# Performance work log

Measured on AMD Instinct MI355X. Metric: run time of the kernel, lower is better.

Reference implementation:

```python
"""One post-norm (DeepNorm) hybrid decoder layer: a macaron pair of half-step SwiGLU FFNs
surrounding a Griffin-style gated merge of three parallel token mixers.

Branches, all reading the same post-normalised residual stream and fed by one combined
input projection:
  A. multi-head latent attention (low-rank compressed q and kv, decoupled shared rotary key)
  B. forgetting attention (FoX): causal softmax with a data-dependent cumulative log-forget bias
  C. cross-attention into BATCH x 256 memory tokens

Inputs:  x (BATCH, SEQ, D_MODEL) f32, mem (BATCH, 256, D_MODEL) f32, positions (BATCH, SEQ) int32,
         per-layer parameters stacked along a leading DEPTH axis.
Output:  (BATCH, SEQ, D_MODEL)
"""
import jax, jax.numpy as jnp
from jax import lax
import numpy as np

D_MODEL = 1024
BATCH = 4
SEQ = 8192
DEPTH = 1

MEM_LEN = 256
MLA_HEADS = 8
MLA_NOPE_DIM = 64
MLA_ROPE_DIM = 32
MLA_V_DIM = 64
MLA_Q_LORA = 384
MLA_KV_LORA = 256
FOX_HEADS = 8
FOX_HEAD_DIM = 64
MEM_HEADS = 4
MEM_HEAD_DIM = 128
N_BRANCHES = 3
D_FF = 2816
BLOCK_Q = 128
ROPE_THETA = 10000.0
LN_EPS = 1e-5
RMS_EPS = 1e-6
DEEPNORM_ALPHA = (2.0 * DEPTH) ** 0.25
DEEPNORM_BETA = (8.0 * DEPTH) ** -0.25
MLA_W = MLA_HEADS * MLA_V_DIM
FOX_W = FOX_HEADS * FOX_HEAD_DIM
MEM_W = MEM_HEADS * MEM_HEAD_DIM
IN_COLS = MLA_Q_LORA + MLA_KV_LORA + MLA_ROPE_DIM + 3 * FOX_W + FOX_HEADS + MEM_W + N_BRANCHES * D_MODEL


def layer_norm(x, g, b):
    xf = x.astype(jnp.float32)
    mu = jnp.mean(xf, axis=-1, keepdims=True)
    var = jnp.mean(jnp.square(xf - mu), axis=-1, keepdims=True)
    y = (xf - mu) * lax.rsqrt(var + LN_EPS)
    return (y * g.astype(jnp.float32) + b.astype(jnp.float32)).astype(x.dtype)


def rms_norm(x, g):
    xf = x.astype(jnp.float32)
    y = xf * lax.rsqrt(jnp.mean(jnp.square(xf), axis=-1, keepdims=True) + RMS_EPS)
    return (y * g.astype(jnp.float32)).astype(x.dtype)


def apply_rope(x, positions):
    half = x.shape[-1] // 2
    inv_freq = ROPE_THETA ** (-jnp.arange(half, dtype=jnp.float32) / half)
    ang = positions.astype(jnp.float32)[..., None] * inv_freq
    cos = jnp.cos(ang)[:, :, None, :].astype(x.dtype)
    sin = jnp.sin(ang)[:, :, None, :].astype(x.dtype)
    x1, x2 = x[..., :half], x[..., half:]
    return jnp.concatenate([x1 * cos - x2 * sin, x2 * cos + x1 * sin], axis=-1)


def swiglu_ffn(x, w_in, w_down):
    a, b = jnp.split(x @ w_in, 2, axis=-1)
    return (jax.nn.silu(a) * b) @ w_down


def causal_block_attention(q, k, v, scale, fcum=None):
    """Causal softmax attention swept over BLOCK_Q-query blocks.
    q, k: (B, H, S, Dk); v: (B, H, S, Dv); fcum: optional (B, H, S) float32 cumulative
    log forget gates F, adding F[t] - F[s] = sum_{s<j<=t} log f_j to logit[t, s]."""
    b, h, s, dk = q.shape
    dv = v.shape[-1]
    nb = s // BLOCK_Q
    q_blocks = q.reshape(b, h, nb, BLOCK_Q, dk).transpose(2, 0, 1, 3, 4)
    key_pos = jnp.arange(s)
    xs = (jnp.arange(nb), q_blocks)
    if fcum is not None:
        xs = xs + (fcum.reshape(b, h, nb, BLOCK_Q).transpose(2, 0, 1, 3),)

    def attend_block(blk):
        i, q_i = blk[0], blk[1]
        logits = jnp.einsum('bhqd,bhkd->bhqk', q_i, k, preferred_element_type=jnp.float32) * scale
        if fcum is not None:
            logits = logits + (blk[2][..., :, None] - fcum[..., None, :])
        q_pos = i * BLOCK_Q + jnp.arange(BLOCK_Q)
        causal = key_pos[None, :] <= q_pos[:, None]
        logits = jnp.where(causal, logits, -jnp.inf)
        p = jax.nn.softmax(logits, axis=-1)
        return jnp.einsum('bhqk,bhkd->bhqd', p.astype(v.dtype), v)

    out = lax.map(attend_block, xs)
    return out.transpose(1, 2, 0, 3, 4).reshape(b, h, s, dv)


def hybrid_mixer(h, mem, positions, w_in, b_gate, mla_q_norm, mla_w_uq, mla_kv_norm, mla_w_ukv,
                 fox_b_f, mem_w_kv, w_br_mla, w_br_fox, w_br_mem, w_out):
    B, S, _ = h.shape
    sizes = (MLA_Q_LORA, MLA_KV_LORA, MLA_ROPE_DIM, FOX_W, FOX_W, FOX_W, FOX_HEADS, MEM_W)
    splits = np.cumsum(sizes).tolist()
    proj = h @ w_in
    c_q, c_kv, k_pe, fq, fk, fv, f_logit, mq, gates = jnp.split(proj, splits, axis=-1)

    q = (rms_norm(c_q, mla_q_norm) @ mla_w_uq).reshape(B, S, MLA_HEADS, MLA_NOPE_DIM + MLA_ROPE_DIM)
    q = jnp.concatenate([q[..., :MLA_NOPE_DIM], apply_rope(q[..., MLA_NOPE_DIM:], positions)], axis=-1)
    kv = (rms_norm(c_kv, mla_kv_norm) @ mla_w_ukv).reshape(B, S, MLA_HEADS, MLA_NOPE_DIM + MLA_V_DIM)
    k_nope, v_mla = kv[..., :MLA_NOPE_DIM], kv[..., MLA_NOPE_DIM:]
    k_rope = apply_rope(k_pe[:, :, None, :], positions)
    k = jnp.concatenate([k_nope, jnp.broadcast_to(k_rope, (B, S, MLA_HEADS, MLA_ROPE_DIM))], axis=-1)
    o_mla = causal_block_attention(q.transpose(0, 2, 1, 3), k.transpose(0, 2, 1, 3),
                                   v_mla.transpose(0, 2, 1, 3),
                                   (MLA_NOPE_DIM + MLA_ROPE_DIM) ** -0.5)
    o_mla = o_mla.transpose(0, 2, 1, 3).reshape(B, S, MLA_W)

    log_f = jax.nn.log_sigmoid((f_logit + fox_b_f).astype(jnp.float32))
    fcum = jnp.cumsum(log_f, axis=1).transpose(0, 2, 1)
    to_heads = lambda t: t.reshape(B, S, FOX_HEADS, FOX_HEAD_DIM).transpose(0, 2, 1, 3)
    o_fox = causal_block_attention(to_heads(fq), to_heads(fk), to_heads(fv),
                                   FOX_HEAD_DIM ** -0.5, fcum)
    o_fox = o_fox.transpose(0, 2, 1, 3).reshape(B, S, FOX_W)

    mk, mv = jnp.split(mem @ mem_w_kv, 2, axis=-1)
    mk = mk.reshape(B, MEM_LEN, MEM_HEADS, MEM_HEAD_DIM)
    mv = mv.reshape(B, MEM_LEN, MEM_HEADS, MEM_HEAD_DIM)
    mqh = mq.reshape(B, S, MEM_HEADS, MEM_HEAD_DIM)
    m_logits = jnp.einsum('bshd,bmhd->bhsm', mqh, mk, preferred_element_type=jnp.float32) * MEM_HEAD_DIM ** -0.5
    m_p = jax.nn.softmax(m_logits, axis=-1).astype(mv.dtype)
    o_mem = jnp.einsum('bhsm,bmhd->bshd', m_p, mv).reshape(B, S, MEM_W)

    g = jax.nn.sigmoid(gates + b_gate).reshape(B, S, N_BRANCHES, D_MODEL)
    merged = (g[:, :, 0] * (o_mla @ w_br_mla)
              + g[:, :, 1] * (o_fox @ w_br_fox)
              + g[:, :, 2] * (o_mem @ w_br_mem))
    return merged @ w_out


def setup_inputs(seed: int = 0) -> dict:
    key = jax.random.key(seed)
    ks = jax.random.split(key, 32)
    L = DEPTH

    def nrm(k, shape, scale):
        return jax.random.normal(k, shape, jnp.float32) * scale

    x = nrm(ks[0], (BATCH, SEQ, D_MODEL), 1.0)
    mem = nrm(ks[1], (BATCH, MEM_LEN, D_MODEL), 1.0)
    start = jax.random.randint(ks[2], (BATCH, 1), 0, 1024, dtype=jnp.int32)
    positions = (start + jnp.arange(SEQ, dtype=jnp.int32)[None, :]).astype(jnp.int32)
    return {
        "x": x,
        "mem": mem,
        "positions": positions,
        "ln1_g": 1.0 + nrm(ks[3], (L, D_MODEL), 0.02),
        "ln1_b": nrm(ks[4], (L, D_MODEL), 0.02),
        "ffn1_w_in": nrm(ks[5], (L, D_MODEL, 2 * D_FF), D_MODEL ** -0.5),
        "ffn1_w_down": nrm(ks[6], (L, D_FF, D_MODEL), D_FF ** -0.5 * DEEPNORM_BETA),
        "w_in": nrm(ks[7], (L, D_MODEL, IN_COLS), D_MODEL ** -0.5),
        "b_gate": nrm(ks[8], (L, N_BRANCHES * D_MODEL), 0.01),
        "mla_q_norm": 1.0 + nrm(ks[9], (L, MLA_Q_LORA), 0.02),
        "mla_w_uq": nrm(ks[10], (L, MLA_Q_LORA, MLA_HEADS * (MLA_NOPE_DIM + MLA_ROPE_DIM)), MLA_Q_LORA ** -0.5),
        "mla_kv_norm": 1.0 + nrm(ks[11], (L, MLA_KV_LORA), 0.02),
        "mla_w_ukv": nrm(ks[12], (L, MLA_KV_LORA, MLA_HEADS * (MLA_NOPE_DIM + MLA_V_DIM)), MLA_KV_LORA ** -0.5),
        "fox_b_f": 2.0 + nrm(ks[13], (L, FOX_HEADS), 0.5),
        "mem_w_kv": nrm(ks[14], (L, D_MODEL, 2 * MEM_W), D_MODEL ** -0.5),
        "w_br_mla": nrm(ks[15], (L, MLA_W, D_MODEL), MLA_W ** -0.5),
        "w_br_fox": nrm(ks[16], (L, FOX_W, D_MODEL), FOX_W ** -0.5),
        "w_br_mem": nrm(ks[17], (L, MEM_W, D_MODEL), MEM_W ** -0.5),
        "w_out": nrm(ks[18], (L, D_MODEL, D_MODEL), D_MODEL ** -0.5 * DEEPNORM_BETA),
        "ln2_g": 1.0 + nrm(ks[19], (L, D_MODEL), 0.02),
        "ln2_b": nrm(ks[20], (L, D_MODEL), 0.02),
        "ffn2_w_in": nrm(ks[21], (L, D_MODEL, 2 * D_FF), D_MODEL ** -0.5),
        "ffn2_w_down": nrm(ks[22], (L, D_FF, D_MODEL), D_FF ** -0.5 * DEEPNORM_BETA),
        "ln3_g": 1.0 + nrm(ks[23], (L, D_MODEL), 0.02),
        "ln3_b": nrm(ks[24], (L, D_MODEL), 0.02),
    }


def reference(x, mem, positions, ln1_g, ln1_b, ffn1_w_in, ffn1_w_down, w_in, b_gate,
              mla_q_norm, mla_w_uq, mla_kv_norm, mla_w_ukv, fox_b_f, mem_w_kv,
              w_br_mla, w_br_fox, w_br_mem, w_out, ln2_g, ln2_b,
              ffn2_w_in, ffn2_w_down, ln3_g, ln3_b):
    for l in range(DEPTH):
        x = layer_norm(DEEPNORM_ALPHA * x + 0.5 * swiglu_ffn(x, ffn1_w_in[l], ffn1_w_down[l]),
                       ln1_g[l], ln1_b[l])
        mix = hybrid_mixer(x, mem, positions, w_in[l], b_gate[l], mla_q_norm[l], mla_w_uq[l],
                           mla_kv_norm[l], mla_w_ukv[l], fox_b_f[l], mem_w_kv[l],
                           w_br_mla[l], w_br_fox[l], w_br_mem[l], w_out[l])
        x = layer_norm(DEEPNORM_ALPHA * x + mix, ln2_g[l], ln2_b[l])
        x = layer_norm(DEEPNORM_ALPHA * x + 0.5 * swiglu_ffn(x, ffn2_w_in[l], ffn2_w_down[l]),
                       ln3_g[l], ln3_b[l])
    return x
```

## Files before the change

### kernel.hip

```cpp
#include <hip/hip_runtime.h>
#include <hip/hip_cooperative_groups.h>
#include <cstdio>
#include <cstdint>
#include <cmath>
namespace cg = cooperative_groups;
namespace pg8 {
#define PG8_LAS __attribute__((address_space(3)))
typedef unsigned short bf16_t;
typedef short bf16x8 __attribute__((ext_vector_type(8)));
typedef float f32x4 __attribute__((ext_vector_type(4)));
typedef unsigned u32x4 __attribute__((ext_vector_type(4)));
constexpr int BM = 256, BK = 64, HALF = 128, HTB = HALF * BK * 2  , STAGE_BYTES = 8 * HTB, NXCD = 8, WGM = 8;

__host__ __device__ __forceinline__ int lds_byte(int r, int c) { const int st = (r >> 4) * 2 + (c >> 5), rr = r & 15, cc = c & 31, ob = rr * 64 + cc * 2; return st * 1024 + (ob ^ (((ob >> 9) & 1) << 5)); }
__host__ __device__ __forceinline__ void stage_rc(int b, int& R, int& C) { const int st = b / 1024, sb = b % 1024, swz = sb ^ (((sb >> 9) & 1) << 5); R = (st >> 1) * 16 + swz / 64; C = (st & 1) * 32 + (swz % 64) / 2; }
__host__ __device__ __forceinline__ int perm32(int rho) { const int n = rho >> 4, i = rho & 15; return 8 * (i >> 2) + 4 * n + (i & 3); }

struct Unit { int pm, pn, am, bn, seg; };
struct Gemm { const bf16_t* A; const bf16_t* Bt; int M, N, K; };

struct StaticOrder {
    int nM, nN, nwg, G, c;
    __host__ __device__ void init(int M, int N, int G_, int c_) { nM = M / BM; nN = N / BM; nwg = nM * nN; G = G_; c = c_; }
    __host__ __device__ bool next(int i, Unit& u) const {
// ... 188 lines not shown
    bf16_t *G, *FQ, *FK, *FV, *MQ, *CQ, *CKV; float* SIDE; const float* bgate;
    __device__ __forceinline__ void operator()(f32x4 (&acc)[2][2][4][2], const Unit& u, int wr, int wc, int fr, int fq) const {
        const int row0 = u.pm * BM + wr * 64 + fr, pn = u.pn;
#pragma unroll
        for (int bj = 0; bj < 2; ++bj) {
            const int col = pn * BM + bj * HALF + wc * 32 + 8 * fq;
            bf16_t* base; int ld, dcol; float sc = 1.f; bool gate = false;
            if (pn < 12) { base = G; ld = 3072; dcol = col; gate = true; }
            else if (pn < 14) { const int c = col - 3072; base = FQ; ld = 768; dcol = (c >> 6) * 96 + (c & 63); sc = 0.125f * LOG2E; }
            else if (pn < 16) { const int c = col - 3584; base = FK; ld = 640; dcol = (c >> 6) * 80 + (c & 63); }
            else if (pn < 18) { base = FV; ld = 512; dcol = col - 4096; }
            else if (pn < 20) { base = MQ; ld = 768; dcol = col - 4608; sc = 0.08838834764831845f * LOG2E; }
            else { const int bc = col - 5120;
                if (bc < 384) { base = CQ; ld = 384; dcol = bc; } else if (bc < 640) { base = CKV; ld = 256; dcol = bc - 384; } else { base = nullptr; ld = 0; dcol = bc; } }
            f32x4 b0 = (f32x4){0.f, 0.f, 0.f, 0.f}, b1 = b0;
            if (gate) { b0 = *(const f32x4*)(bgate + col); b1 = *(const f32x4*)(bgate + col + 4); }
            const bool side = (pn == 22) && (bj == 1) && (wc == 0 || (wc == 1 && fq == 0));
#pragma unroll
            for (int ai = 0; ai < 2; ++ai)
#pragma unroll
                for (int m = 0; m < 4; ++m) { const size_t row = (size_t)(row0 + ai * HALF + m * 16);
                    f32x4 v0 = acc[ai][bj][m][0], v1 = acc[ai][bj][m][1];
                    if (gate) {
#pragma unroll
                        for (int i = 0; i < 4; ++i) { v0[i] = sigm(v0[i] + b0[i]); v1[i] = sigm(v1[i] + b1[i]); } }
                    else { v0 = v0 * sc; v1 = v1 * sc; }
                    if (base) *(u32x4*)(base + row * ld + dcol) = pack8(v0, v1);
                    if (side) { float* sp = SIDE + row * 40 + (dcol - 640); *(f32x4*)sp = v0; *(f32x4*)(sp + 4) = v1; } }
        }
    }
};
struct EpiKvup {
    static constexpr bool PERM = true; static __device__ __forceinline__ bool keep(const Unit&) { return false; }
    bf16_t* KN; bf16_t* VM;
    __device__ __forceinline__ void operator()(f32x4 (&acc)[2][2][4][2], const Unit& u, int wr, int wc, int fr, int fq) const {
        const int row0 = u.pm * BM + wr * 64 + fr; bf16_t* base = ((wc < 2) ? KN : VM) + (2 * u.pn) * 64 + (wc & 1) * 32 + 8 * fq;
#pragma unroll
        for (int ai = 0; ai < 2; ++ai)
#pragma unroll
            for (int m = 0; m < 4; ++m) { bf16_t* rowp = base + (size_t)(row0 + ai * HALF + m * 16) * 512;
#pragma unroll
                for (int bj = 0; bj < 2; ++bj) *(u32x4*)(rowp + bj * 64) = pack8(acc[ai][bj][m][0], acc[ai][bj][m][1]); }
    }
};
struct EpiBranch {
    static constexpr bool PERM = true; static __device__ __forceinline__ bool keep(const Unit& u) { return u.seg < 2; }
    const bf16_t* G; bf16_t* MG;
    __device__ __forceinline__ void operator()(f32x4 (&acc)[2][2][4][2], const Unit& u, int wr, int wc, int fr, int fq) const {
        const int row0 = u.pm * BM + wr * 64 + fr, col0 = u.pn * BM + wc * 32 + 8 * fq, seg = u.seg;
#pragma unroll
        for (int ai = 0; ai < 2; ++ai)
#pragma unroll
            for (int m = 0; m < 4; ++m) { const size_t row = (size_t)(row0 + ai * HALF + m * 16);
#pragma unroll
                for (int bj = 0; bj < 2; ++bj) { const int col = col0 + bj * HALF;
                    f32x4 ga0, ga1; unpack8(*(const u32x4*)(G + row * 3072 + seg * 1024 + col), ga0, ga1);
                    if (seg < 2) { f32x4 gb0, gb1; unpack8(*(const u32x4*)(G + row * 3072 + (seg + 1) * 1024 + col), gb0, gb1);
#pragma unroll
                        for (int i = 0; i < 4; ++i) { acc[ai][bj][m][0][i] *= fmaxf(ga0[i], 1e-30f) / fmaxf(gb0[i], 1e-30f); acc[ai][bj][m][1][i] *= fmaxf(ga1[i], 1e-30f) / fmaxf(gb1[i], 1e-30f); } }
                    else { f32x4 v0, v1;
#pragma unroll
                        for (int i = 0; i < 4; ++i) { v0[i] = acc[ai][bj][m][0][i] * fmaxf(ga0[i], 1e-30f); v1[i] = acc[ai][bj][m][1][i] * fmaxf(ga1[i], 1e-30f); }
                        *(u32x4*)(MG + row * 1024 + col) = pack8(v0, v1); } } }
    }
};
}

namespace att {
using pg8::bf16_t;
typedef short bf16x8 __attribute__((ext_vector_type(8)));
typedef short s16x4 __attribute__((ext_vector_type(4)));
typedef float f32x16 __attribute__((ext_vector_type(16)));
typedef unsigned u32x4 __attribute__((ext_vector_type(4)));
typedef unsigned u32x2 __attribute__((ext_vector_type(2)));
typedef float f32x4 __attribute__((ext_vector_type(4)));
#define ATT_LAS __attribute__((address_space(3)))
struct Args {
    const bf16_t* Q; int qp;
    const bf16_t* KA; int kap;
    const bf16_t* KB; int kbp;
    const bf16_t* V; int vp;
    bf16_t* O; int op;
    const float* RC; const float* RSN;
};
__device__ __forceinline__ unsigned cvtpk(float lo, float hi) { unsigned r; asm volatile("v_cvt_pk_bf16_f32 %0, %1, %2" : "=v"(r) : "v"(lo), "v"(hi)); return r; }
__device__ __forceinline__ s16x4 vtr(const ATT_LAS unsigned char* p) { return __builtin_bit_cast(s16x4, __builtin_amdgcn_ds_read_tr16_b64_v4i16((ATT_LAS s16x4*)p)); }

template <int DKC, int DVB, bool CAUSAL, bool ROPE, int RG>
__device__ __forceinline__ void attn_unit(const Args a, long qrow0, long krow0, int q0, int NT, ATT_LAS unsigned char* lds) {
    int tid_ = threadIdx.x; asm volatile("" : "+v"(tid_));
    const int tid = tid_, lane = tid & 63, r32 = lane & 31, hi = lane >> 5;
    const int wid = __builtin_amdgcn_readfirstlane(tid >> 6);
    constexpr int KSLOT = DKC * 2048, VSLOT = DVB * 4096, NKC = 2 * DKC, KL = (NKC + 7) / 8, VL = (DVB * 4 + 7) / 8;
    ATT_LAS unsigned char* Kb = lds; ATT_LAS unsigned char* Vb = lds + 2 * KSLOT;
    const int wrow = wid * 32 * RG;
    bf16x8 qr[RG][DKC];
#pragma unroll
    for (int g = 0; g < RG; ++g) {
        const bf16_t* qrow = a.Q + (size_t)(qrow0 + wrow + g * 32 + r32) * a.qp + hi * 8;
#pragma unroll
        for (int c = 0; c < DKC; ++c) qr[g][c] = *(const bf16x8*)(qrow + c * 16);
        if constexpr (ROPE) {
            const size_t trow = (size_t)(qrow0 + wrow + g * 32 + r32) * 16 + 8 * hi;
            const f32x4 c0 = *(const f32x4*)(a.RC + trow), c1 = *(const f32x4*)(a.RC + trow + 4), s0 = *(const f32x4*)(a.RSN + trow), s1 = *(const f32x4*)(a.RSN + trow + 4);
            bf16x8 x1 = qr[g][4], x2 = qr[g][5];
#pragma unroll
            for (int j = 0; j < 8; ++j) { const float cc = j < 4 ? c0[j & 3] : c1[j & 3], ss = j < 4 ? s0[j & 3] : s1[j & 3];
                const float a1 = __uint_as_float((unsigned)(unsigned short)x1[j] << 16), a2 = __uint_as_float((unsigned)(unsigned short)x2[j] << 16);
                const float r1 = a1 * cc - a2 * ss, r2 = a2 * cc + a1 * ss;
                x1[j] = (short)(cvtpk(r1, 0.f) & 0xffffu); x2[j] = (short)(cvtpk(r2, 0.f) & 0xffffu); }
            qr[g][4] = x1; qr[g][5] = x2;
        }
    }
#define ATT_DMA(t, buf) do { const size_t kr_ = (size_t)(krow0 + 64 * (t)); \
    _Pragma("unroll") for (int j = 0; j < KL; ++j) { const int c8 = wid + 8 * j; if (c8 < NKC) { \
        const bf16_t* src = (c8 < 8) ? (a.KA + (kr_ + lane) * a.kap + c8 * 8) : (a.KB + (kr_ + lane) * a.kbp + (c8 - 8) * 8); \
        __builtin_amdgcn_global_load_lds((const unsigned*)src, (ATT_LAS unsigned*)(Kb + (buf) * KSLOT + c8 * 1024), 16, 0, 0); } } \
    _Pragma("unroll") for (int j = 0; j < VL; ++j) { const int pc = wid + 8 * j; if (pc < DVB * 4) { \
        __builtin_amdgcn_global_load_lds((const unsigned*)(a.V + (kr_ + 16 * (pc & 3) + (lane >> 2)) * a.vp + 32 * (pc >> 2) + (lane & 3) * 8), (ATT_LAS unsigned*)(Vb + (buf) * VSLOT + pc * 1024), 16, 0, 0); } } } while (0)
    ATT_DMA(0, 0);
    asm volatile("s_waitcnt vmcnt(0)" ::: "memory");
    __syncthreads();
    f32x16 o[RG][DVB];
    float mrun[RG], lrun[RG];
#pragma unroll
    for (int g = 0; g < RG; ++g) { mrun[g] = -1e30f; lrun[g] = 0.f;
#pragma unroll
        for (int d = 0; d < DVB; ++d)
#pragma unroll
            for (int r = 0; r < 16; ++r) o[g][d][r] = 0.f; }
    const int koff = hi * 1024 + r32 * 16;
    const int voff = ((lane >> 4) & 1) * 32 + (lane & 3) * 8 + (4 * hi + ((lane & 15) >> 2)) * 64;
    const int qw0 = q0 + wrow;
    for (int t = 0; t < NT; ++t) {
        const int buf = t & 1;
        if (t + 1 < NT) ATT_DMA(t + 1, buf ^ 1);
        const bool active = !CAUSAL || (64 * t <= qw0 + 32 * RG - 1);
        if (active) {
            f32x16 s0[RG], s1[RG];
#pragma unroll
            for (int g = 0; g < RG; ++g)
#pragma unroll
                for (int r = 0; r < 16; ++r) { s0[g][r] = 0.f; s1[g][r] = 0.f; }
            const ATT_LAS unsigned char* kp = Kb + buf * KSLOT + koff;
#pragma unroll
            for (int c = 0; c < DKC; ++c) {
                const bf16x8 k0 = *(const ATT_LAS bf16x8*)(kp + c * 2048), k1 = *(const ATT_LAS bf16x8*)(kp + c * 2048 + 512);
#pragma unroll
                for (int g = 0; g < RG; ++g) {
                    s0[g] = __builtin_amdgcn_mfma_f32_32x32x16_bf16(k0, qr[g][c], s0[g], 0, 0, 0);
                    s1[g] = __builtin_amdgcn_mfma_f32_32x32x16_bf16(k1, qr[g][c], s1[g], 0, 0, 0);
                }
            }
            u32x4 pw[RG][4];
#pragma unroll
            for (int g = 0; g < RG; ++g) {
                if (CAUSAL && (64 * t + 63 > qw0 + 32 * g)) {
                    const int kb = 64 * t + 4 * hi, qpos = qw0 + 32 * g + r32;
#pragma unroll
                    for (int r = 0; r < 16; ++r) { const int kv = kb + (r & 3) + 8 * (r >> 2); if (kv > qpos) s0[g][r] = -INFINITY; if (kv + 32 > qpos) s1[g][r] = -INFINITY; }
                }
                float rm = __builtin_fmaxf(s0[g][0], s1[g][0]);
#pragma unroll
                for (int r = 1; r < 16; ++r) rm = __builtin_fmaxf(__builtin_fmaxf(rm, s0[g][r]), s1[g][r]);
                rm = __builtin_fmaxf(rm, __shfl_xor(rm, 32));
                const float mn = __builtin_fmaxf(mrun[g], rm);
                if (__builtin_amdgcn_ballot_w64(mn > mrun[g]) != 0ull) {
                    const float alpha = __builtin_amdgcn_exp2f(mrun[g] - mn);
                    lrun[g] *= alpha;
#pragma unroll
                    for (int d = 0; d < DVB; ++d)
#pragma unroll
                        for (int r = 0; r < 16; ++r) o[g][d][r] *= alpha;
                    mrun[g] = mn;
                }
                float sum = 0.f;
#pragma unroll
                for (int r = 0; r < 16; ++r) { s0[g][r] = __builtin_amdgcn_exp2f(s0[g][r] - mn); s1[g][r] = __builtin_amdgcn_exp2f(s1[g][r] - mn); sum += s0[g][r] + s1[g][r]; }
                lrun[g] += sum;
#pragma unroll
                for (int i = 0; i < 4; ++i) { pw[g][0][i] = cvtpk(s0[g][2 * i], s0[g][2 * i + 1]); pw[g][1][i] = cvtpk(s0[g][8 + 2 * i], s0[g][9 + 2 * i]);
                    pw[g][2][i] = cvtpk(s1[g][2 * i], s1[g][2 * i + 1]); pw[g][3][i] = cvtpk(s1[g][8 + 2 * i], s1[g][9 + 2 * i]); }
            }
            const ATT_LAS unsigned char* vpp = Vb + buf * VSLOT + voff;
#pragma unroll
            for (int d = 0; d < DVB; ++d)
#pragma unroll
                for (int ks = 0; ks < 4; ++ks) {
                    const s16x4 lo = vtr(vpp + d * 4096 + ks * 1024), hh = vtr(vpp + d * 4096 + ks * 1024 + 512);
                    const bf16x8 vf = (bf16x8){lo[0], lo[1], lo[2], lo[3], hh[0], hh[1], hh[2], hh[3]};
#pragma unroll
                    for (int g = 0; g < RG; ++g) o[g][d] = __builtin_amdgcn_mfma_f32_32x32x16_bf16(vf, __builtin_bit_cast(bf16x8, pw[g][ks]), o[g][d], 0, 0, 0);
                }
        }
        asm volatile("s_waitcnt vmcnt(0)" ::: "memory");
        __syncthreads();
    }
#pragma unroll
    for (int g = 0; g < RG; ++g) {
        const float lt = lrun[g] + __shfl_xor(lrun[g], 32);
        const float inv = 1.f / lt;
        bf16_t* orow = a.O + (size_t)(qrow0 + wrow + g * 32 + r32) * a.op + 4 * hi;
#pragma unroll
        for (int d = 0; d < DVB; ++d)
#pragma unroll
            for (int gg = 0; gg < 4; ++gg) { u32x2 w; w.x = cvtpk(o[g][d][4 * gg] * inv, o[g][d][4 * gg + 1] * inv); w.y = cvtpk(o[g][d][4 * gg + 2] * inv, o[g][d][4 * gg + 3] * inv);
                *(u32x2*)(orow + 32 * d + 8 * gg) = w; }
    }
#undef ATT_DMA
}
}

using pg8::bf16_t; using pg8::f32x4; using pg8::u32x4;
#define LAS __attribute__((address_space(3)))
constexpr int NB = 4, S = 8192, T = NB * S, D = 1024, FF = 2816, NPROJ = 5888, NWAVES = 8;
constexpr float ALPHA = 1.189207115002721f;
constexpr size_t MiB = 1u << 20;
constexpr size_t WS_RS = 2 * MiB;
constexpr size_t WS_RC = 3 * MiB;
constexpr size_t WS_RSN = 5 * MiB;
constexpr size_t WS_SIDE = 7 * MiB;
constexpr size_t WS_MEMB = 12 * MiB;
constexpr size_t WS_MEMKV = 14 * MiB;
constexpr size_t WS_WIN = 16 * MiB;
constexpr size_t WS_WUQ = 28 * MiB;
constexpr size_t WS_WUKV = 29 * MiB;
constexpr size_t WS_WMKV = 30 * MiB;
constexpr size_t WS_KR = 32 * MiB;
constexpr size_t WS_XB = 34 * MiB;
constexpr size_t WS_QM = 34 * MiB;
constexpr size_t WS_WBR = 82 * MiB;
constexpr size_t WS_WOUT = 87 * MiB;
constexpr size_t WS_H = 98 * MiB;
constexpr size_t WS_G = 98 * MiB;
constexpr size_t WS_SLOT0 = 290 * MiB;
constexpr size_t WS_FQ = 338 * MiB;
constexpr size_t WS_MQ = 386 * MiB;
constexpr size_t WS_FK = 434 * MiB;
constexpr size_t WS_FV = 474 * MiB;
constexpr size_t WS_KN = 434 * MiB;
constexpr size_t WS_VM = 466 * MiB;
constexpr size_t WS_MG = 434 * MiB;
constexpr size_t WS_WA = 480 * MiB;
constexpr size_t WS_WD = 491 * MiB;
constexpr size_t WS_END = 512 * MiB;
static_assert(WS_FV + (size_t)T * 512 * 2 <= WS_END && WS_WD + (size_t)1024 * 2816 * 2 <= WS_END && WS_FQ - WS_SLOT0 == (size_t)T * 768 * 2 && WS_MQ - WS_FQ == (size_t)T * 768 * 2, "ws map");
constexpr int LDS_BYTES = 147456;

__device__ __forceinline__ unsigned f2bf(float f) { unsigned u = __builtin_bit_cast(unsigned, f); return (u + 0x7fffu + ((u >> 16) & 1u)) >> 16; }
__device__ __forceinline__ unsigned pk2(float lo, float hi) { return f2bf(lo) | (f2bf(hi) << 16); }
__device__ __forceinline__ float bf2f(unsigned b) { return __uint_as_float(b << 16); }
__device__ __forceinline__ float wave_sum(float v) {
#pragma unroll
    for (int o = 1; o < 64; o <<= 1) v += __shfl_xor(v, o);
    return v;
}
#define LDS_WAIT() asm volatile("s_waitcnt lgkmcnt(0)" ::: "memory")

__device__ __forceinline__ int map_ffn(int c) { return c < FF ? ((c >> 7) << 8) + (c & 127) : (((c - FF) >> 7) << 8) + 128 + ((c - FF) & 127); }
__device__ __forceinline__ int map_win(int c) {
    if (c < 384) return 5120 + c;
    if (c < 640) return 5504 + (c - 384);
    if (c < 672) return 5760 + (c - 640);
    if (c < 1184) return 3072 + (c - 672);
    if (c < 1696) return 3584 + (c - 1184);
    if (c < 2208) return 4096 + (c - 1696);
    if (c < 2216) return 5792 + (c - 2208);
    if (c < 2728) return 4608 + (c - 2216);
    return c - 2728;
}
template <int MODE>
__device__ __forceinline__ void tr_mat(const float* __restrict__ W, int K, int N, const float* __restrict__ ks, bf16_t* WT, int ldt, int kmul, LAS float* scr, int gw, int NGW, int lane) {
    const int nblk = (N + 31) / 32, items = (K / 64) * nblk;
    for (int it = gw; it < items; it += NGW) {
        const int kb = it / nblk, nb = it % nblk, k0 = 64 * kb, n0 = 32 * nb;
        const int nn = n0 + (lane & 31); const bool ok = nn < N;
#pragma unroll 8
        for (int i = 0; i < 32; ++i) { const int kk = 2 * i + (lane >> 5); float v = ok ? W[(size_t)(k0 + kk) * N + nn] : 0.f; if (ks) v *= ks[k0 + kk]; scr[kk * 33 + (lane & 31)] = v; }
        LDS_WAIT(); asm volatile("" ::: "memory");
        const int c = lane & 7, dc = kb * kmul + 8 * c;
// ... 29 lines not shown
#define XB_XCNT(j)  (256  + 64 * (j))
#define XB_XSUB(j)  (1280 + 64 * (j))
#define XB_XGEN(j)  (2304 + 64 * (j))
#define XB_TOP      3328
#define XB_TOPGEN   3392
#define XCD_BAR_WORDS 3456
#define XB_SPIN_CAP (1u << 18)

__device__ __forceinline__ unsigned xb_ld(unsigned* p)              { return __hip_atomic_load(p, __ATOMIC_RELAXED, __HIP_MEMORY_SCOPE_AGENT); }
__device__ __forceinline__ unsigned xb_add(unsigned* p, unsigned v) { return __hip_atomic_fetch_add(p, v, __ATOMIC_RELAXED, __HIP_MEMORY_SCOPE_AGENT); }
__device__ __forceinline__ unsigned xb_xcc_id() { return (unsigned)__builtin_amdgcn_s_getreg((3 << 11) | 20) & 0xFu; }
#define XB_SPIN(cond, bar) do { unsigned _sp = 0; while (cond) { __builtin_amdgcn_s_sleep(1); \
    if ((++_sp & 255u) == 0u) { if (xb_ld(&(bar)[XB_TMO])) break; if (_sp > XB_SPIN_CAP) { atomicAdd(&(bar)[XB_TMO], 1u); break; } } } } while (0)

struct XcdBarrier {
    unsigned* bar; unsigned x;
    volatile LAS unsigned* st;
};

__device__ __forceinline__ XcdBarrier xcd_barrier_post(unsigned* bar, volatile LAS unsigned* st) {
    XcdBarrier b; b.bar = bar; b.x = xb_xcc_id(); b.st = st;
    if (threadIdx.x == 0) (void)xb_add(&bar[XB_XCNT(b.x)], 1u);
    return b;
}
__device__ __forceinline__ void xcd_barrier_complete(unsigned* bar, unsigned x, unsigned& nloc, unsigned& nx) {
    const unsigned G = gridDim.x * gridDim.y * gridDim.z;
    unsigned sum, cnt, mine, sp = 0u;
    for (;;) {
        sum = 0u; cnt = 0u; mine = 0u;
#pragma unroll
        for (unsigned j = 0; j < 16; ++j) { const unsigned c = xb_ld(&bar[XB_XCNT(j)]); sum += c; cnt += (c > 0u) ? 1u : 0u; mine = (j == x) ? c : mine; }
        if (sum == G) break;
        __builtin_amdgcn_s_sleep(1);
        if ((++sp & 255u) == 0u) { if (xb_ld(&bar[XB_TMO])) break; if (sp > XB_SPIN_CAP) { atomicAdd(&bar[XB_TMO], 1u); break; } }
    }
    nloc = mine > 0u ? mine : 1u; nx = cnt > 0u ? cnt : 1u;
}

__device__ __forceinline__ void xcd_barrier(const XcdBarrier& b) {
    asm volatile("s_waitcnt vmcnt(0)" ::: "memory");
    __syncthreads();
    if (threadIdx.x == 0) {
        unsigned* bar = b.bar;
        __builtin_amdgcn_s_waitcnt(0);
        unsigned nloc = b.st[0], nx = b.st[1];
        if (nloc == 0u) { xcd_barrier_complete(bar, b.x, nloc, nx); b.st[0] = nloc; b.st[1] = nx; }
        const unsigned old = xb_add(&bar[XB_XSUB(b.x)], 1u);
        const unsigned gen = old / nloc;
        if (old + 1u == (gen + 1u) * nloc) {
            __builtin_amdgcn_fence(__ATOMIC_RELEASE, "agent");
            asm volatile("s_waitcnt vmcnt(0)" ::: "memory");
            const unsigned og = xb_add(&bar[XB_TOP], 1u);
            const unsigned tg = og / nx;
            if (og + 1u == (tg + 1u) * nx) xb_add(&bar[XB_TOPGEN], 1u);
            else XB_SPIN(xb_ld(&bar[XB_TOPGEN]) == tg, bar);
            __builtin_amdgcn_fence(__ATOMIC_ACQUIRE, "agent");
            xb_add(&bar[XB_XGEN(b.x)], 1u);
            asm volatile("s_waitcnt vmcnt(0)" ::: "memory");
        } else {
            XB_SPIN(xb_ld(&bar[XB_XGEN(b.x)]) == gen, bar);
            __builtin_amdgcn_fence(__ATOMIC_ACQUIRE, "agent");
            asm volatile("s_waitcnt vmcnt(0)" ::: "memory");
        }
    }
    __syncthreads();
}

#ifndef PH_MASK
#define PH_MASK 0xFFFF
#endif
struct Params { const float* in[25]; float* out; unsigned char* ws; };

__global__ void __launch_bounds__(NWAVES * 64) mega_fwd(Params p) {
    extern __shared__ __attribute__((aligned(16))) unsigned char lds_raw[];
    cg::grid_group grid = cg::this_grid();
    LAS unsigned char* lds = (LAS unsigned char*)lds_raw;
    const int tid = threadIdx.x, lane = tid & 63, wave = __builtin_amdgcn_readfirstlane(tid >> 6);
    const int G = gridDim.x, bx = blockIdx.x;
    const int gw = bx * NWAVES + wave, NGW = G * NWAVES;
    const size_t gt = (size_t)bx * (NWAVES * 64) + tid, NTH = (size_t)G * (NWAVES * 64);
    unsigned char* ws = p.ws;
    const float* x = p.in[0]; const float* mem = p.in[1]; const int* positions = (const int*)p.in[2];
    float* R = p.out;
    float* RS = (float*)(ws + WS_RS); float* RC = (float*)(ws + WS_RC); float* RSN = (float*)(ws + WS_RSN); float* SIDE = (float*)(ws + WS_SIDE);
    bf16_t* MEMB = (bf16_t*)(ws + WS_MEMB); bf16_t* MEMKV = (bf16_t*)(ws + WS_MEMKV);
    bf16_t* WIN = (bf16_t*)(ws + WS_WIN); bf16_t* WUQ = (bf16_t*)(ws + WS_WUQ); bf16_t* WUKV = (bf16_t*)(ws + WS_WUKV); bf16_t* WMKV = (bf16_t*)(ws + WS_WMKV);
    bf16_t* KR = (bf16_t*)(ws + WS_KR); bf16_t* XB = (bf16_t*)(ws + WS_XB); bf16_t* QM = (bf16_t*)(ws + WS_QM); bf16_t* WBR = (bf16_t*)(ws + WS_WBR); bf16_t* WOUT = (bf16_t*)(ws + WS_WOUT);
    bf16_t* HB = (bf16_t*)(ws + WS_H); bf16_t* GB = (bf16_t*)(ws + WS_G); bf16_t* SLOT0 = (bf16_t*)(ws + WS_SLOT0); bf16_t* CQ = SLOT0; bf16_t* CKV = SLOT0 + (size_t)T * 384; bf16_t* FQ = (bf16_t*)(ws + WS_FQ); bf16_t* MQ = (bf16_t*)(ws + WS_MQ);
    bf16_t* FK = (bf16_t*)(ws + WS_FK); bf16_t* FV = (bf16_t*)(ws + WS_FV); bf16_t* KN = (bf16_t*)(ws + WS_KN); bf16_t* VM = (bf16_t*)(ws + WS_VM); bf16_t* MG = (bf16_t*)(ws + WS_MG);
    bf16_t* WA = (bf16_t*)(ws + WS_WA); bf16_t* WD = (bf16_t*)(ws + WS_WD);
    LAS float* scr = (LAS float*)(lds + wave * 16384);
    volatile LAS unsigned* MISC = (volatile LAS unsigned*)(lds + 131072 + 256);
    if (tid < 2) MISC[tid] = 0u;
    unsigned* barw = (unsigned*)ws;
    if (bx == 0) for (int i = tid; i < XCD_BAR_WORDS; i += NWAVES * 64) barw[i] = 0u;

#if (PH_MASK >> 0) & 1
    tr_mat<1>(p.in[5], D, 2 * FF, nullptr, WA, D, 64, scr, gw, NGW, lane);
    tr_mat<0>(p.in[6], FF, D, nullptr, WD, FF, 64, scr, gw, NGW, lane);
    tr_mat<2>(p.in[7], D, 5800, nullptr, WIN, D, 64, scr, gw, NGW, lane);
    tr_mat<0>(p.in[10], 384, 768, p.in[9], WUQ, 384, 64, scr, gw, NGW, lane);
    tr_mat<0>(p.in[12], 256, 1024, p.in[11], WUKV, 256, 64, scr, gw, NGW, lane);
    tr_mat<0>(p.in[14], D, 1024, nullptr, WMKV, D, 64, scr, gw, NGW, lane);
    for (size_t i = gt * 8; i < (size_t)88 * D; i += NTH * 8) *(u32x4*)(WIN + (size_t)5800 * D + i) = (u32x4){0u, 0u, 0u, 0u};
    cvt_copy(x, XB, (size_t)T * D, gt, NTH);
    cvt_copy(mem, MEMB, (size_t)NB * 256 * D, gt, NTH);
    for (size_t i = gt; i < (size_t)T * 16; i += NTH) {
        const int row = (int)(i >> 4), f = (int)(i & 15);
        const float invf = (float)exp2(-(double)f * (13.287712379549449 / 16.0));
        const float ang = (float)positions[row] * invf;
        const double rev = (double)ang * 0.15915494309189535; const float fr = (float)(rev - __builtin_rint(rev));
        RC[i] = __builtin_amdgcn_cosf(fr); RSN[i] = __builtin_amdgcn_sinf(fr);
    }
#endif
    grid.sync();
    const XcdBarrier xb = xcd_barrier_post(barw, MISC);

#if (PH_MASK >> 1) & 1
    { pg8::Gemm g{XB, WA, T, 2 * FF, D}; pg8::StaticOrder so; so.init(T, 2 * FF, G, bx);
      pg8::EpiSwiglu E{HB, FF}; pg8::gemm_phase<pg8::EpiSwiglu, pg8::StaticOrder, true>(lds, g, so, E); }
#endif
    xcd_barrier(xb);
#if (PH_MASK >> 2) & 1
    { pg8::Gemm g{HB, WD, T, D, FF}; pg8::StaticOrder so; so.init(T, D, G, bx);
      pg8::EpiRes E{x, R, ALPHA, 0.5f}; pg8::gemm_phase<pg8::EpiRes, pg8::StaticOrder, true>(lds, g, so, E); }
#endif
    xcd_barrier(xb);
#if (PH_MASK >> 3) & 1
    for (int m = gw; m < T; m += NGW) ln_row(R + (size_t)m * D, p.in[3], p.in[4], R + (size_t)m * D, XB + (size_t)m * D, lane);
    { pg8::Gemm g{MEMB, WMKV, NB * 256, 1024, D}; pg8::StaticOrder so; so.init(NB * 256, 1024, G, (bx + 128) % G);
      pg8::EpiPlain E{MEMKV, 1024, 1.f}; pg8::gemm_phase<pg8::EpiPlain, pg8::StaticOrder, true>(lds, g, so, E); }
#endif
    xcd_barrier(xb);
#if (PH_MASK >> 4) & 1
    { pg8::Gemm g{XB, WIN, T, NPROJ, D}; pg8::StaticOrder so; so.init(T, NPROJ, G, bx);
      pg8::EpiProj E{GB, FQ, FK, FV, MQ, CQ, CKV, SIDE, p.in[8]}; pg8::gemm_phase<pg8::EpiProj, pg8::StaticOrder, true>(lds, g, so, E); }
#endif
    xcd_barrier(xb);
#if (PH_MASK >> 5) & 1
    if (bx < 32) {
        const int b = bx >> 3, h = bx & 7; LAS double* sh = (LAS double*)lds;
        const float bfh = p.in[13][h]; float lf[16]; double loc = 0.0;
#pragma unroll
        for (int j = 0; j < 16; ++j) { const float xx = SIDE[((size_t)b * S + 16 * tid + j) * 40 + 32 + h] + bfh; lf[j] = fminf(xx, 0.f) - log1pf(__expf(-fabsf(xx))); loc += (double)lf[j]; }
        sh[tid] = loc; __syncthreads();
        double run = 0.0; for (int j = 0; j < tid; ++j) run += sh[j];
#pragma unroll
        for (int j = 0; j < 16; ++j) { run += (double)lf[j];
            const float f2 = (float)(run * 1.4426950408889634);
            const unsigned h1 = f2bf(f2); const float r1 = f2 - bf2f(h1); const unsigned h2 = f2bf(r1); const float r2 = r1 - bf2f(h2); const unsigned h3 = f2bf(r2);
            const size_t row = (size_t)b * S + 16 * tid + j; const unsigned one = 0x3f80u, z = 0u;
            u32x4* qd = (u32x4*)(FQ + row * 768 + h * 96 + 64);
            qd[0] = (u32x4){one | (one << 16), one | (h1 << 16), h2 | (h3 << 16), z}; qd[1] = (u32x4){z, z, z, z}; qd[2] = (u32x4){z, z, z, z}; qd[3] = (u32x4){z, z, z, z};
            u32x4* kd = (u32x4*)(FK + row * 640 + h * 80 + 64);
            const unsigned n1 = h1 ^ 0x8000u, n2 = h2 ^ 0x8000u, n3 = h3 ^ 0x8000u;
            kd[0] = (u32x4){n1 | (n2 << 16), n3 | (one << 16), one | (one << 16), z}; kd[1] = (u32x4){z, z, z, z}; }
        __syncthreads();
    }
    for (int m = gw; m < T; m += NGW) {
        f32x4 a0, a1, c0, c1; float sq = 0.f, sq2 = 0.f;
        if (lane < 48) { pg8::unpack8(*(const u32x4*)(CQ + (size_t)m * 384 + lane * 8), a0, a1);
#pragma unroll
            for (int i = 0; i < 4; ++i) sq += a0[i] * a0[i] + a1[i] * a1[i]; }
        if (lane < 32) { pg8::unpack8(*(const u32x4*)(CKV + (size_t)m * 256 + lane * 8), c0, c1);
#pragma unroll
            for (int i = 0; i < 4; ++i) sq2 += c0[i] * c0[i] + c1[i] * c1[i]; }
        const float rq = 1.f / sqrtf(wave_sum(sq) * (1.f / 384.f) + 1e-6f), rkv = 1.f / sqrtf(wave_sum(sq2) * (1.f / 256.f) + 1e-6f);
        if (lane < 48) *(u32x4*)(CQ + (size_t)m * 384 + lane * 8) = pg8::pack8(a0 * rq, a1 * rq);
        if (lane < 32) *(u32x4*)(CKV + (size_t)m * 256 + lane * 8) = pg8::pack8(c0 * rkv, c1 * rkv);
        if (lane < 16) { const float x1 = SIDE[(size_t)m * 40 + lane], x2 = SIDE[(size_t)m * 40 + 16 + lane], c = RC[(size_t)m * 16 + lane], s = RSN[(size_t)m * 16 + lane];
            KR[(size_t)m * 32 + lane] = (bf16_t)f2bf(x1 * c - x2 * s); KR[(size_t)m * 32 + 16 + lane] = (bf16_t)f2bf(x2 * c + x1 * s); }
        if (lane < 32) *(u32x4*)(MQ + (size_t)m * 768 + 512 + lane * 8) = (u32x4){0u, 0u, 0u, 0u};
    }
    tr_mat<0>(p.in[15], 512, D, nullptr, WBR, 768, 96, scr, gw, NGW, lane);
    tr_mat<0>(p.in[16], 512, D, nullptr, WBR + (size_t)1024 * 768, 768, 96, scr, gw, NGW, lane);
    tr_mat<0>(p.in[17], 512, D, nullptr, WBR + (size_t)2048 * 768, 768, 64, scr, gw, NGW, lane);
    tr_mat<0>(p.in[18], D, D, nullptr, WOUT, D, 64, scr, gw, NGW, lane);
    for (size_t i = gt; i < (size_t)3 * 1024 * 32; i += NTH) {
        const int r = (int)(i >> 5), c = (int)(i & 31); bf16_t* rowp = WBR + (size_t)r * 768;
        const int col = (r < 2048) ? ((c >> 2) * 96 + 64 + (c & 3) * 8) : (512 + c * 8);
        *(u32x4*)(rowp + col) = (u32x4){0u, 0u, 0u, 0u};
    }
    __syncthreads();
    for (int u = bx; u < NB * 4 * 32; u += G) {
        const int b = u >> 7, hm = (u >> 5) & 3, qb = u & 31;
        att::Args a{MQ + hm * 128, 768, MEMKV + hm * 128, 1024, MEMKV + hm * 128 + 64, 1024, MEMKV + 512 + hm * 128, 1024, MQ + hm * 128, 768, nullptr, nullptr};
        att::attn_unit<8, 4, false, false, 1>(a, (long)b * S + qb * 256, (long)b * 256, 0, 4, lds);
    }
#endif
    xcd_barrier(xb);
#if (PH_MASK >> 6) & 1
    for (int u = bx; u < 512; u += G) {
        const int v = u & 255, i = u >> 8, vcu = (v & 7) * 32 + (v >> 3), bh = vcu >> 3, s = vcu & 7;
        const int qb = (i == 0) ? s : 15 - s; const int b = bh >> 3, h = bh & 7;
        att::Args a{FQ + h * 96, 768, FK + h * 80, 640, FK + h * 80 + 64, 640, FV + h * 64, 512, FQ + h * 96, 768, nullptr, nullptr};
        att::attn_unit<5, 2, true, false, 2>(a, (long)b * S + qb * 512, (long)b * S, qb * 512, 8 * (qb + 1), lds);
    }
#endif
    xcd_barrier(xb);
#if (PH_MASK >> 7) & 1
    { pg8::Gemm g{CQ, WUQ, T, 768, 384}; pg8::StaticOrder so; so.init(T, 768, G, bx);
      pg8::EpiPlain E{QM, 768, 0.10206207261596577f * pg8::LOG2E}; pg8::gemm_phase<pg8::EpiPlain, pg8::StaticOrder, true>(lds, g, so, E); }
    { pg8::Gemm g{CKV, WUKV, T, 1024, 256}; pg8::StaticOrder so; so.init(T, 1024, G, bx);
      pg8::EpiKvup E{KN, VM}; pg8::gemm_phase<pg8::EpiKvup, pg8::StaticOrder, true>(lds, g, so, E); }
#endif
    xcd_barrier(xb);
#if (PH_MASK >> 8) & 1
    for (int u = bx; u < 512; u += G) {
        const int v = u & 255, i = u >> 8, vcu = (v & 7) * 32 + (v >> 3), bh = vcu >> 3, s = vcu & 7;
        const int qb = (i == 0) ? s : 15 - s; const int b = bh >> 3, h = bh & 7;
        att::Args a{QM + h * 96, 768, KN + h * 64, 512, KR, 32, VM + h * 64, 512, SLOT0 + h * 96, 768, RC, RSN};
        att::attn_unit<6, 2, true, true, 2>(a, (long)b * S + qb * 512, (long)b * S, qb * 512, 8 * (qb + 1), lds);
    }
#endif
    xcd_barrier(xb);
#if (PH_MASK >> 9) & 1
    { pg8::Gemm g{SLOT0, WBR, T, D, 768}; pg8::SegOrder so; so.init(T, D, G, bx, 3);
      pg8::EpiBranch E{GB, MG}; pg8::gemm_phase<pg8::EpiBranch, pg8::SegOrder, true>(lds, g, so, E); }
#endif
    xcd_barrier(xb);
#if (PH_MASK >> 10) & 1
    { pg8::Gemm g{MG, WOUT, T, D, D}; pg8::StaticOrder so; so.init(T, D, G, bx);
      pg8::EpiRes E{R, R, ALPHA, 1.f}; pg8::gemm_phase<pg8::EpiRes, pg8::StaticOrder, true>(lds, g, so, E); }
#endif
    xcd_barrier(xb);
#if (PH_MASK >> 11) & 1
    for (int m = gw; m < T; m += NGW) ln_row(R + (size_t)m * D, p.in[19], p.in[20], R + (size_t)m * D, XB + (size_t)m * D, lane);
    tr_mat<1>(p.in[21], D, 2 * FF, nullptr, WA, D, 64, scr, gw, NGW, lane);
    tr_mat<0>(p.in[22], FF, D, nullptr, WD, FF, 64, scr, gw, NGW, lane);
#endif
    xcd_barrier(xb);
#if (PH_MASK >> 12) & 1
    { pg8::Gemm g{XB, WA, T, 2 * FF, D}; pg8::StaticOrder so; so.init(T, 2 * FF, G, bx);
      pg8::EpiSwiglu E{HB, FF}; pg8::gemm_phase<pg8::EpiSwiglu, pg8::StaticOrder, true>(lds, g, so, E); }
#endif
    xcd_barrier(xb);
#if (PH_MASK >> 13) & 1
    { pg8::Gemm g{HB, WD, T, D, FF}; pg8::StaticOrder so; so.init(T, D, G, bx);
      pg8::EpiRes E{R, R, ALPHA, 0.5f}; pg8::gemm_phase<pg8::EpiRes, pg8::StaticOrder, true>(lds, g, so, E); }
#endif
    xcd_barrier(xb);
#if (PH_MASK >> 14) & 1
    for (int m = gw; m < T; m += NGW) ln_row(R + (size_t)m * D, p.in[23], p.in[24], R + (size_t)m * D, nullptr, lane);
#endif
}

extern "C" void kernel_launch(void* const* d_in, const int* in_sizes, int n_in, void* d_out, int out_size, void* d_ws, size_t ws_size, hipStream_t stream) {
    static int grid = 0;
    if (grid == 0) {
        if (n_in != 25 || out_size != T * D || ws_size < WS_END) { fprintf(stderr, "kernel_launch: unexpected shapes (n_in %d out %d ws %zu)\n", n_in, out_size, ws_size); grid = -1; return; }
        int dev = 0, cus = 0, per = 0;
        (void)hipGetDevice(&dev); (void)hipDeviceGetAttribute(&cus, hipDeviceAttributeMultiprocessorCount, dev);
        (void)hipFuncSetAttribute((const void*)mega_fwd, hipFuncAttributeMaxDynamicSharedMemorySize, LDS_BYTES);
        (void)hipOccupancyMaxActiveBlocksPerMultiprocessor(&per, (const void*)mega_fwd, NWAVES * 64, LDS_BYTES);
        if (per < 1) per = 1;
        grid = cus * per;
        fprintf(stderr, "kernel_launch: grid %d (cus %d x %d), ws %zu\n", grid, cus, per, ws_size);
    }
    if (grid < 0) return;
    Params p{};
    for (int i = 0; i < 25; ++i) p.in[i] = (const float*)d_in[i];
    p.out = (float*)d_out; p.ws = (unsigned char*)d_ws;
    void* args[] = {&p};
    const hipError_t e = hipLaunchCooperativeKernel((const void*)mega_fwd, dim3(grid), dim3(NWAVES * 64), args, LDS_BYTES, stream);
    if (e != hipSuccess) fprintf(stderr, "kernel_launch: cooperative launch failed: %s (grid %d)\n", hipGetErrorString(e), grid);
}
```

Measured before the change: 3.278 ms.

## Prune decayed FoX key tiles using a score upper bound and reverse tile order

Forgetting attention now walks key tiles from the diagonal backwards. Before the loop it computes a per-row upper bound on any score: the query norm times the per-head maximum key norm, plus the cumulative forget term. Once the bound minus the forget decay at a tile edge falls 40 log2 units below the running max for every row in a wave, that wave stops. When all eight waves are done, counted with LDS atomics, the whole workgroup exits the loop early. The preprocessing pass gains a per-head key-norm max and an f32 table of cumulative forget values. This adds an extra key read, atomics and lgkm waits, in exchange for skipping most causal tiles when the forget gates decay quickly.

```diff
diff --git a/kernel.hip b/kernel.hip
--- a/kernel.hip
+++ b/kernel.hip
@@ -294,11 +294,12 @@
     const bf16_t* V; int vp;
     bf16_t* O; int op;
     const float* RC; const float* RSN;
+    const float* F2; float kmax;
 };
 __device__ __forceinline__ unsigned cvtpk(float lo, float hi) { unsigned r; asm volatile("v_cvt_pk_bf16_f32 %0, %1, %2" : "=v"(r) : "v"(lo), "v"(hi)); return r; }
 __device__ __forceinline__ s16x4 vtr(const ATT_LAS unsigned char* p) { return __builtin_bit_cast(s16x4, __builtin_amdgcn_ds_read_tr16_b64_v4i16((ATT_LAS s16x4*)p)); }
 
-template <int DKC, int DVB, bool CAUSAL, bool ROPE, int RG>
+template <int DKC, int DVB, bool CAUSAL, bool ROPE, int RG, bool PRUNE>
 __device__ __forceinline__ void attn_unit(const Args a, long qrow0, long krow0, int q0, int NT, ATT_LAS unsigned char* lds) {
     int tid_ = threadIdx.x; asm volatile("" : "+v"(tid_));
     const int tid = tid_, lane = tid & 63, r32 = lane & 31, hi = lane >> 5;
@@ -330,7 +331,20 @@
         __builtin_amdgcn_global_load_lds((const unsigned*)src, (ATT_LAS unsigned*)(Kb + (buf) * KSLOT + c8 * 1024), 16, 0, 0); } } \
     _Pragma("unroll") for (int j = 0; j < VL; ++j) { const int pc = wid + 8 * j; if (pc < DVB * 4) { \
         __builtin_amdgcn_global_load_lds((const unsigned*)(a.V + (kr_ + 16 * (pc & 3) + (lane >> 2)) * a.vp + 32 * (pc >> 2) + (lane & 3) * 8), (ATT_LAS unsigned*)(Vb + (buf) * VSLOT + pc * 1024), 16, 0, 0); } } } while (0)
-    ATT_DMA(0, 0);
+    float ub[RG]; bool gdone[RG]; bool wdone = false;
+    ATT_LAS unsigned* cnt = (ATT_LAS unsigned*)(lds + 2 * KSLOT + 2 * VSLOT);
+    if constexpr (PRUNE) {
+#pragma unroll
+        for (int g = 0; g < RG; ++g) { float nq = 0.f;
+#pragma unroll
+            for (int c = 0; c < 4; ++c)
+#pragma unroll
+                for (int j = 0; j < 8; ++j) { const float v = __uint_as_float((unsigned)(unsigned short)qr[g][c][j] << 16); nq += v * v; }
+            nq += __shfl_xor(nq, 32);
+            ub[g] = sqrtf(nq) * a.kmax + 2.f + a.F2[q0 + wrow + g * 32 + r32]; gdone[g] = false; }
+        if (tid == 0) cnt[0] = 0u;
+    }
+    ATT_DMA(PRUNE ? NT - 1 : 0, 0);
     asm volatile("s_waitcnt vmcnt(0)" ::: "memory");
     __syncthreads();
     f32x16 o[RG][DVB];
@@ -344,10 +358,11 @@
     const int koff = hi * 1024 + r32 * 16;
     const int voff = ((lane >> 4) & 1) * 32 + (lane & 3) * 8 + (4 * hi + ((lane & 15) >> 2)) * 64;
     const int qw0 = q0 + wrow;
-    for (int t = 0; t < NT; ++t) {
-        const int buf = t & 1;
-        if (t + 1 < NT) ATT_DMA(t + 1, buf ^ 1);
-        const bool active = !CAUSAL || (64 * t <= qw0 + 32 * RG - 1);
+    for (int it = 0; it < NT; ++it) {
+        const int t = PRUNE ? NT - 1 - it : it, buf = it & 1;
+        if constexpr (PRUNE) { if (tid == 0) cnt[(it + 1) % 3] = 0u; }
+        if (it + 1 < NT) ATT_DMA(PRUNE ? t - 1 : t + 1, buf ^ 1);
+        const bool active = (!CAUSAL || (64 * t <= qw0 + 32 * RG - 1)) && !(PRUNE && wdone);
         if (active) {
             f32x16 s0[RG], s1[RG];
 #pragma unroll
@@ -390,6 +405,8 @@
 #pragma unroll
                 for (int r = 0; r < 16; ++r) { s0[g][r] = __builtin_amdgcn_exp2f(s0[g][r] - mn); s1[g][r] = __builtin_amdgcn_exp2f(s1[g][r] - mn); sum += s0[g][r] + s1[g][r]; }
                 lrun[g] += sum;
+                if constexpr (PRUNE) { if (t > 0) { const float f2e = a.F2[64 * t - 1];
+                    if (__builtin_amdgcn_ballot_w64((ub[g] - f2e - mrun[g]) < -40.f) == ~0ull) gdone[g] = true; } }
 #pragma unroll
                 for (int i = 0; i < 4; ++i) { pw[g][0][i] = cvtpk(s0[g][2 * i], s0[g][2 * i + 1]); pw[g][1][i] = cvtpk(s0[g][8 + 2 * i], s0[g][9 + 2 * i]);
                     pw[g][2][i] = cvtpk(s1[g][2 * i], s1[g][2 * i + 1]); pw[g][3][i] = cvtpk(s1[g][8 + 2 * i], s1[g][9 + 2 * i]); }
@@ -405,9 +422,16 @@
                     for (int g = 0; g < RG; ++g) o[g][d] = __builtin_amdgcn_mfma_f32_32x32x16_bf16(vf, __builtin_bit_cast(bf16x8, pw[g][ks]), o[g][d], 0, 0, 0);
                 }
         }
-        asm volatile("s_waitcnt vmcnt(0)" ::: "memory");
+        if constexpr (PRUNE) { bool all = true;
+#pragma unroll
+            for (int g = 0; g < RG; ++g) all = all && gdone[g];
+            wdone = wdone || all;
+            if (wdone && lane == 0) __hip_atomic_fetch_add(cnt + (it % 3), 1u, __ATOMIC_RELAXED, __HIP_MEMORY_SCOPE_WORKGROUP); }
+        asm volatile("s_waitcnt vmcnt(0) lgkmcnt(0)" ::: "memory");
         __syncthreads();
-    }
+        if constexpr (PRUNE) { if (((volatile ATT_LAS unsigned*)cnt)[it % 3] == 8u) break; }
+    }
+    if constexpr (PRUNE) __syncthreads();
 #pragma unroll
     for (int g = 0; g < RG; ++g) {
         const float lt = lrun[g] + __shfl_xor(lrun[g], 32);
@@ -603,7 +627,7 @@
     unsigned char* ws = p.ws;
     const float* x = p.in[0]; const float* mem = p.in[1]; const int* positions = (const int*)p.in[2];
     float* R = p.out;
-    float* RS = (float*)(ws + WS_RS); float* RC = (float*)(ws + WS_RC); float* RSN = (float*)(ws + WS_RSN); float* SIDE = (float*)(ws + WS_SIDE);
+    float* KMAX = (float*)(ws + WS_RS); float* F2T = (float*)(ws + 1 * MiB); float* RC = (float*)(ws + WS_RC); float* RSN = (float*)(ws + WS_RSN); float* SIDE = (float*)(ws + WS_SIDE);
     bf16_t* MEMB = (bf16_t*)(ws + WS_MEMB); bf16_t* MEMKV = (bf16_t*)(ws + WS_MEMKV);
     bf16_t* WIN = (bf16_t*)(ws + WS_WIN); bf16_t* WUQ = (bf16_t*)(ws + WS_WUQ); bf16_t* WUKV = (bf16_t*)(ws + WS_WUKV); bf16_t* WMKV = (bf16_t*)(ws + WS_WMKV);
     bf16_t* KR = (bf16_t*)(ws + WS_KR); bf16_t* XB = (bf16_t*)(ws + WS_XB); bf16_t* QM = (bf16_t*)(ws + WS_QM); bf16_t* WBR = (bf16_t*)(ws + WS_WBR); bf16_t* WOUT = (bf16_t*)(ws + WS_WOUT);
@@ -664,13 +688,29 @@
         const float bfh = p.in[13][h]; float lf[16]; double loc = 0.0;
 #pragma unroll
         for (int j = 0; j < 16; ++j) { const float xx = SIDE[((size_t)b * S + 16 * tid + j) * 40 + 32 + h] + bfh; lf[j] = fminf(xx, 0.f) - log1pf(__expf(-fabsf(xx))); loc += (double)lf[j]; }
+        float kmx = 0.f;
+        for (int j = 0; j < 16; ++j) { const bf16_t* kr = FK + ((size_t)b * S + 16 * tid + j) * 640 + h * 80; float sq = 0.f;
+#pragma unroll
+            for (int c = 0; c < 8; ++c) { f32x4 k0, k1; pg8::unpack8(*(const u32x4*)(kr + 8 * c), k0, k1);
+#pragma unroll
+                for (int i = 0; i < 4; ++i) sq += k0[i] * k0[i] + k1[i] * k1[i]; }
+            kmx = fmaxf(kmx, sq); }
+#pragma unroll
+        for (int o = 1; o < 64; o <<= 1) kmx = fmaxf(kmx, __shfl_xor(kmx, o));
+        LAS float* shk = (LAS float*)(lds + 8192);
+        if (lane == 0) shk[wave] = kmx;
         sh[tid] = loc; __syncthreads();
+        if (tid == 0) { float mk = shk[0];
+#pragma unroll
+            for (int w = 1; w < 8; ++w) mk = fmaxf(mk, shk[w]);
+            KMAX[bx] = sqrtf(mk) * 1.001f; }
         double run = 0.0; for (int j = 0; j < tid; ++j) run += sh[j];
 #pragma unroll
         for (int j = 0; j < 16; ++j) { run += (double)lf[j];
             const float f2 = (float)(run * 1.4426950408889634);
             const unsigned h1 = f2bf(f2); const float r1 = f2 - bf2f(h1); const unsigned h2 = f2bf(r1); const float r2 = r1 - bf2f(h2); const unsigned h3 = f2bf(r2);
             const size_t row = (size_t)b * S + 16 * tid + j; const unsigned one = 0x3f80u, z = 0u;
+            F2T[(size_t)bx * S + 16 * tid + j] = f2;
             u32x4* qd = (u32x4*)(FQ + row * 768 + h * 96 + 64);
             qd[0] = (u32x4){one | (one << 16), one | (h1 << 16), h2 | (h3 << 16), z}; qd[1] = (u32x4){z, z, z, z}; qd[2] = (u32x4){z, z, z, z}; qd[3] = (u32x4){z, z, z, z};
             u32x4* kd = (u32x4*)(FK + row * 640 + h * 80 + 64);
@@ -705,8 +745,8 @@
     __syncthreads();
     for (int u = bx; u < NB * 4 * 32; u += G) {
         const int b = u >> 7, hm = (u >> 5) & 3, qb = u & 31;
-        att::Args a{MQ + hm * 128, 768, MEMKV + hm * 128, 1024, MEMKV + hm * 128 + 64, 1024, MEMKV + 512 + hm * 128, 1024, MQ + hm * 128, 768, nullptr, nullptr};
-        att::attn_unit<8, 4, false, false, 1>(a, (long)b * S + qb * 256, (long)b * 256, 0, 4, lds);
+        att::Args a{MQ + hm * 128, 768, MEMKV + hm * 128, 1024, MEMKV + hm * 128 + 64, 1024, MEMKV + 512 + hm * 128, 1024, MQ + hm * 128, 768, nullptr, nullptr, nullptr, 0.f};
+        att::attn_unit<8, 4, false, false, 1, false>(a, (long)b * S + qb * 256, (long)b * 256, 0, 4, lds);
     }
 #endif
     xcd_barrier(xb);
@@ -714,8 +754,8 @@
     for (int u = bx; u < 512; u += G) {
         const int v = u & 255, i = u >> 8, vcu = (v & 7) * 32 + (v >> 3), bh = vcu >> 3, s = vcu & 7;
         const int qb = (i == 0) ? s : 15 - s; const int b = bh >> 3, h = bh & 7;
-        att::Args a{FQ + h * 96, 768, FK + h * 80, 640, FK + h * 80 + 64, 640, FV + h * 64, 512, FQ + h * 96, 768, nullptr, nullptr};
-        att::attn_unit<5, 2, true, false, 2>(a, (long)b * S + qb * 512, (long)b * S, qb * 512, 8 * (qb + 1), lds);
+        att::Args a{FQ + h * 96, 768, FK + h * 80, 640, FK + h * 80 + 64, 640, FV + h * 64, 512, FQ + h * 96, 768, nullptr, nullptr, F2T + (size_t)bh * S, KMAX[bh]};
+        att::attn_unit<5, 2, true, false, 2, true>(a, (long)b * S + qb * 512, (long)b * S, qb * 512, 8 * (qb + 1), lds);
     }
 #endif
     xcd_barrier(xb);
@@ -730,8 +770,8 @@
     for (int u = bx; u < 512; u += G) {
         const int v = u & 255, i = u >> 8, vcu = (v & 7) * 32 + (v >> 3), bh = vcu >> 3, s = vcu & 7;
         const int qb = (i == 0) ? s : 15 - s; const int b = bh >> 3, h = bh & 7;
-        att::Args a{QM + h * 96, 768, KN + h * 64, 512, KR, 32, VM + h * 64, 512, SLOT0 + h * 96, 768, RC, RSN};
-        att::attn_unit<6, 2, true, true, 2>(a, (long)b * S + qb * 512, (long)b * S, qb * 512, 8 * (qb + 1), lds);
+        att::Args a{QM + h * 96, 768, KN + h * 64, 512, KR, 32, VM + h * 64, 512, SLOT0 + h * 96, 768, RC, RSN, nullptr, 0.f};
+        att::attn_unit<6, 2, true, true, 2, false>(a, (long)b * S + qb * 512, (long)b * S, qb * 512, 8 * (qb + 1), lds);
     }
 #endif
     xcd_barrier(xb);
```

Result: faster. 3.015 ms (-8.0%).
